# Optimization experiments

Measured on AMD Instinct MI355X. Metric: run time of the kernel, lower is better.

## Reference

```python
"""Hybrid backbone block for a diffusion / flow-matching generator over latent tokens.

Two trunk layers. Each layer: half-step SwiGLU FFN -> parallel token mixers (multi-scale pooling,
GQA with qk-RMSNorm and 2-D axial rotary, chunked spatial-gating MLP) merged by per-branch sigmoid
gates -> half-step SwiGLU FFN. Every sub-layer is pre-RMSNorm + adaLN (shift, scale, gate) from SiLU(c)
for latent tokens and from SiLU(c_ctx) for context tokens. Context tokens share the trunk weights and
form an un-noised prefix: they read only context tokens; latent tokens read all context keys in attention.

Inputs:  x (BATCH, SEQ, D_MODEL), c (BATCH, D_MODEL), ctx (BATCH, CTX_LEN, D_MODEL), c_ctx (D_MODEL,)
         plus per-layer weights stacked on a leading DEPTH axis.
Output:  (BATCH, SEQ, D_MODEL) latent stream after the final RMSNorm.
"""
import jax, jax.numpy as jnp
from jax import lax

D_MODEL = 1024
BATCH = 16
SEQ = 2048
DEPTH = 2

GRID_W = 64
CTX_LEN = 256
N_HEADS = 8
N_KV_HEADS = 2
HEAD_DIM = 64
ATTN_WIDTH = N_HEADS * HEAD_DIM
KV_WIDTH = N_KV_HEADS * HEAD_DIM
Q_BLOCK = 128
ROPE_THETA = 10000.0
POOL_WINDOWS = (2, 4, 8, 16)
POOL_GROUPS = 4
POOL_GROUP_DIM = 64
POOL_WIDTH = POOL_GROUPS * POOL_GROUP_DIM
SGU_GROUPS = 4
SGU_GROUP_DIM = 64
SGU_WIDTH = SGU_GROUPS * SGU_GROUP_DIM
CHUNK = 128
N_BRANCHES = 3
D_FF = 2816
EPS = 1e-6
N_MOD = 9
OFF_Q = 0
OFF_K = OFF_Q + ATTN_WIDTH
OFF_V = OFF_K + KV_WIDTH
OFF_POOL = OFF_V + KV_WIDTH
OFF_SGU = OFF_POOL + POOL_WIDTH
OFF_GATE = OFF_SGU + 2 * SGU_WIDTH
IN_COLS = OFF_GATE + N_BRANCHES * D_MODEL


def rms_norm(x, g):
    xf = x.astype(jnp.float32)
    y = xf * lax.rsqrt(jnp.mean(xf * xf, axis=-1, keepdims=True) + EPS)
    return (y * g.astype(jnp.float32)).astype(x.dtype)


def modulate(x, g, shift, scale):
    return rms_norm(x, g) * (1 + scale) + shift


def adaln(cond, w, b):
    mod = jax.nn.silu(cond) @ w + b
    return jnp.split(mod[..., None, :], N_MOD, axis=-1)


def swiglu(x, w13, w2):
    a, b = jnp.split(x @ w13, 2, axis=-1)
    return (jax.nn.silu(a) * b) @ w2


def split_cols(p):
    return (p[..., OFF_Q:OFF_K], p[..., OFF_K:OFF_V], p[..., OFF_V:OFF_POOL],
            p[..., OFF_POOL:OFF_SGU], p[..., OFF_SGU:OFF_GATE], p[..., OFF_GATE:IN_COLS])


def axial_rope_tables(L):
    rows = L // GRID_W
    row = jnp.broadcast_to(jnp.arange(rows, dtype=jnp.int32)[:, None], (rows, GRID_W)).reshape(-1)
    col = jnp.broadcast_to(jnp.arange(GRID_W, dtype=jnp.int32)[None, :], (rows, GRID_W)).reshape(-1)
    half = HEAD_DIM // 2
    inv_freq = ROPE_THETA ** (-jnp.arange(0, half, 2, dtype=jnp.float32) / half)
    ang = jnp.stack([row.astype(jnp.float32)[:, None] * inv_freq[None, :],
                     col.astype(jnp.float32)[:, None] * inv_freq[None, :]])
    return jnp.cos(ang), jnp.sin(ang)


def rope_1d(x, cos, sin):
    cos = cos.astype(x.dtype)[None, :, None, :]
    sin = sin.astype(x.dtype)[None, :, None, :]
    x1, x2 = jnp.split(x, 2, axis=-1)
    return jnp.concatenate([x1 * cos - x2 * sin, x2 * cos + x1 * sin], axis=-1)


def apply_axial_rope(x, cos, sin):
    xr, xc = jnp.split(x, 2, axis=-1)
    return jnp.concatenate([rope_1d(xr, cos[0], sin[0]), rope_1d(xc, cos[1], sin[1])], axis=-1)


def gqa_softmax(q, k, v):
    s = jnp.einsum('bqkgd,bskd->bkgqs', q, k).astype(jnp.float32) * (HEAD_DIM ** -0.5)
    p = jax.nn.softmax(s, axis=-1).astype(v.dtype)
    return jnp.einsum('bkgqs,bskd->bqkgd', p, v)


def latent_attention(q, k_lat, v_lat, k_ctx, v_ctx):
    B, L = q.shape[0], q.shape[1]
    G = N_HEADS // N_KV_HEADS
    k_all = jnp.concatenate([k_lat, k_ctx], axis=1)
    v_all = jnp.concatenate([v_lat, v_ctx], axis=1)
    nblk = L // Q_BLOCK
    qb = q.reshape(B, nblk, Q_BLOCK, N_KV_HEADS, G, HEAD_DIM).transpose(1, 0, 2, 3, 4, 5)
    out = lax.map(lambda qblk: gqa_softmax(qblk, k_all, v_all), qb)
    return out.transpose(1, 0, 2, 3, 4, 5).reshape(B, L, ATTN_WIDTH)


def context_attention(q, k, v):
    B, C = q.shape[0], q.shape[1]
    G = N_HEADS // N_KV_HEADS
    out = gqa_softmax(q.reshape(B, C, N_KV_HEADS, G, HEAD_DIM), k, v)
    return out.reshape(B, C, ATTN_WIDTH)


def pool_mix(x, w, scale):
    B, L = x.shape[0], x.shape[1]
    xg = x.reshape(B, L, POOL_GROUPS, POOL_GROUP_DIM)
    xf = xg.astype(jnp.float32)
    cs = jnp.concatenate([jnp.zeros((B, 1, POOL_GROUPS, POOL_GROUP_DIM), jnp.float32),
                          jnp.cumsum(xf, axis=1)], axis=1)
    t = jnp.arange(L, dtype=jnp.int32)
    means = []
    for gi, win in enumerate(POOL_WINDOWS):
        lo = jnp.clip(t - win // 2, 0, L)
        hi = jnp.clip(t + win // 2, 0, L)
        cnt = (hi - lo).astype(jnp.float32)[None, :, None]
        means.append((cs[:, hi, gi] - cs[:, lo, gi]) / cnt)
    pooled = (jnp.stack(means, axis=2) - xf).astype(x.dtype)
    y = jnp.einsum('blgc,gcd->blgd', pooled, w).reshape(B, L, POOL_WIDTH)
    return y * scale


def sgu_mix(uv, norm_g, w_s, b_s):
    B, L = uv.shape[0], uv.shape[1]
    u, v = jnp.split(jax.nn.gelu(uv), 2, axis=-1)
    v = rms_norm(v, norm_g)
    vc = v.reshape(B, L // CHUNK, CHUNK, SGU_GROUPS, SGU_GROUP_DIM)
    s = jnp.einsum('gts,bnsgc->bntgc', w_s, vc) + b_s.T[None, None, :, :, None]
    return u * s.reshape(B, L, SGU_WIDTH)


def merge_branches(pool_out, attn_out, sgu_out, gate_logits, w_br_pool, w_br_attn, w_br_sgu, w_out):
    g = jax.nn.sigmoid(gate_logits)
    merged = (g[..., :D_MODEL] * (pool_out @ w_br_pool)
              + g[..., D_MODEL:2 * D_MODEL] * (attn_out @ w_br_attn)
              + g[..., 2 * D_MODEL:] * (sgu_out @ w_br_sgu))
    return merged @ w_out


def setup_inputs(seed: int = 0) -> dict:
    key = jax.random.key(seed)
    ks = jax.random.split(key, 26)
    f32 = jnp.float32

    def nrm(k, shape, scale):
        return jax.random.normal(k, shape, f32) * scale

    def gain(k, shape):
        return 1.0 + 0.05 * jax.random.normal(k, shape, f32)

    D = D_MODEL
    return {
        'x': nrm(ks[0], (BATCH, SEQ, D), 1.0),
        'c': nrm(ks[1], (BATCH, D), 1.0),
        'ctx': nrm(ks[2], (BATCH, CTX_LEN, D), 1.0),
        'c_ctx': nrm(ks[3], (D,), 1.0),
        'w_ada': nrm(ks[4], (DEPTH, D, N_MOD * D), 0.5 * D ** -0.5),
        'b_ada': nrm(ks[5], (DEPTH, N_MOD * D), 0.02),
        'norm_ffn1': gain(ks[6], (DEPTH, D)),
        'ffn1_w13': nrm(ks[7], (DEPTH, D, 2 * D_FF), D ** -0.5),
        'ffn1_w2': nrm(ks[8], (DEPTH, D_FF, D), D_FF ** -0.5),
        'norm_mix': gain(ks[9], (DEPTH, D)),
        'w_in': nrm(ks[10], (DEPTH, D, IN_COLS), D ** -0.5),
        'q_norm': gain(ks[11], (DEPTH, HEAD_DIM)),
        'k_norm': gain(ks[12], (DEPTH, HEAD_DIM)),
        'pool_w': nrm(ks[13], (DEPTH, POOL_GROUPS, POOL_GROUP_DIM, POOL_GROUP_DIM), POOL_GROUP_DIM ** -0.5),
        'pool_scale': gain(ks[14], (DEPTH, POOL_WIDTH)),
        'sgu_norm': gain(ks[15], (DEPTH, SGU_WIDTH)),
        'sgu_w': nrm(ks[16], (DEPTH, SGU_GROUPS, CHUNK, CHUNK), CHUNK ** -0.5),
        'sgu_b': 1.0 + nrm(ks[17], (DEPTH, SGU_GROUPS, CHUNK), 0.02),
        'w_br_pool': nrm(ks[18], (DEPTH, POOL_WIDTH, D), POOL_WIDTH ** -0.5),
        'w_br_attn': nrm(ks[19], (DEPTH, ATTN_WIDTH, D), ATTN_WIDTH ** -0.5),
        'w_br_sgu': nrm(ks[20], (DEPTH, SGU_WIDTH, D), SGU_WIDTH ** -0.5),
        'w_out': nrm(ks[21], (DEPTH, D, D), D ** -0.5),
        'norm_ffn2': gain(ks[22], (DEPTH, D)),
        'ffn2_w13': nrm(ks[23], (DEPTH, D, 2 * D_FF), D ** -0.5),
        'ffn2_w2': nrm(ks[24], (DEPTH, D_FF, D), D_FF ** -0.5),
        'final_norm': gain(ks[25], (D,)),
    }


def reference(x, c, ctx, c_ctx, w_ada, b_ada, norm_ffn1, ffn1_w13, ffn1_w2, norm_mix, w_in,
              q_norm, k_norm, pool_w, pool_scale, sgu_norm, sgu_w, sgu_b, w_br_pool, w_br_attn,
              w_br_sgu, w_out, norm_ffn2, ffn2_w13, ffn2_w2, final_norm):
    B, L = x.shape[0], x.shape[1]
    C = ctx.shape[1]
    cos, sin = axial_rope_tables(L)
    h, hc = x, ctx
    for l in range(DEPTH):
        last = l == DEPTH - 1
        m = adaln(c, w_ada[l], b_ada[l])
        mc = adaln(c_ctx, w_ada[l], b_ada[l])

        h = h + 0.5 * m[2] * swiglu(modulate(h, norm_ffn1[l], m[0], m[1]), ffn1_w13[l], ffn1_w2[l])
        hc = hc + 0.5 * mc[2] * swiglu(modulate(hc, norm_ffn1[l], mc[0], mc[1]), ffn1_w13[l], ffn1_w2[l])

        hn = modulate(h, norm_mix[l], m[3], m[4])
        hnc = modulate(hc, norm_mix[l], mc[3], mc[4])
        q, k, v, pool_in, sgu_in, gate_logits = split_cols(hn @ w_in[l])
        q = apply_axial_rope(rms_norm(q.reshape(B, L, N_HEADS, HEAD_DIM), q_norm[l]), cos, sin)
        k = apply_axial_rope(rms_norm(k.reshape(B, L, N_KV_HEADS, HEAD_DIM), k_norm[l]), cos, sin)
        v = v.reshape(B, L, N_KV_HEADS, HEAD_DIM)
        if last:
            kv_c = hnc @ w_in[l][:, OFF_K:OFF_POOL]
            k_c, v_c = kv_c[..., :KV_WIDTH], kv_c[..., KV_WIDTH:]
        else:
            q_c, k_c, v_c, pool_c, sgu_c, gate_c = split_cols(hnc @ w_in[l])
        k_c = rms_norm(k_c.reshape(B, C, N_KV_HEADS, HEAD_DIM), k_norm[l])
        v_c = v_c.reshape(B, C, N_KV_HEADS, HEAD_DIM)

        attn = latent_attention(q, k, v, k_c, v_c)
        out = merge_branches(pool_mix(pool_in, pool_w[l], pool_scale[l]), attn,
                             sgu_mix(sgu_in, sgu_norm[l], sgu_w[l], sgu_b[l]), gate_logits,
                             w_br_pool[l], w_br_attn[l], w_br_sgu[l], w_out[l])
        h = h + m[5] * out

        if not last:
            q_c = rms_norm(q_c.reshape(B, C, N_HEADS, HEAD_DIM), q_norm[l])
            attn_c = context_attention(q_c, k_c, v_c)
            out_c = merge_branches(pool_mix(pool_c, pool_w[l], pool_scale[l]), attn_c,
                                   sgu_mix(sgu_c, sgu_norm[l], sgu_w[l], sgu_b[l]), gate_c,
                                   w_br_pool[l], w_br_attn[l], w_br_sgu[l], w_out[l])
            hc = hc + mc[5] * out_c
            hc = hc + 0.5 * mc[8] * swiglu(modulate(hc, norm_ffn2[l], mc[6], mc[7]), ffn2_w13[l], ffn2_w2[l])

        h = h + 0.5 * m[8] * swiglu(modulate(h, norm_ffn2[l], m[6], m[7]), ffn2_w13[l], ffn2_w2[l])
    return rms_norm(h, final_norm)
```

## Files before the change

### kernel.hip

```cpp
#include <hip/hip_runtime.h>
#include <hip/hip_cooperative_groups.h>
#include <cstdio>
#include <cstdint>
namespace cg = cooperative_groups;

#ifndef REPEAT_MASK
#define REPEAT_MASK 0
#endif
#ifndef EXTRA_BAR
#define EXTRA_BAR 0
#endif
#ifndef MK_ONE_LAUNCH
#define MK_ONE_LAUNCH 1
#endif

#define LAS __attribute__((address_space(3)))
typedef unsigned short bf16_t;
typedef short bf16x8 __attribute__((ext_vector_type(8)));
typedef float f32x4 __attribute__((ext_vector_type(4)));
typedef float f32x16 __attribute__((ext_vector_type(16)));
typedef unsigned u32x4 __attribute__((ext_vector_type(4)));
typedef unsigned u32x2 __attribute__((ext_vector_type(2)));
typedef float f32x2_t __attribute__((ext_vector_type(2)));
typedef __bf16 bf16x2_t __attribute__((ext_vector_type(2)));

constexpr int DM = 1024, NBATCH = 16, SEQ = 2048, CTXL = 256;
constexpr int TL = NBATCH * SEQ;
constexpr int TC = NBATCH * CTXL;
constexpr int TT = TL + TC;
constexpr int DFF = 2816, NIN = 4608, NPC = 1536, NGC = 3072, NMOD = 9 * DM;
constexpr int KVPOS = SEQ + CTXL;
constexpr float EPS = 1e-6f;
constexpr float QSCALE = 0.125f * 1.4426950408889634f;

constexpr size_t MiB = 1u << 20;
constexpr size_t al256(size_t x) { return (x + 255) & ~(size_t)255; }
constexpr size_t SZ_W13 = (size_t)2 * DFF * DM * 2, SZ_W2 = (size_t)DM * DFF * 2, SZ_WIN = (size_t)NIN * DM * 2, SZ_WSQ = (size_t)DM * DM * 2;
constexpr size_t WS_W13A = 0;
constexpr size_t WS_W2A = WS_W13A + SZ_W13;
constexpr size_t WS_WIN = WS_W2A + SZ_W2;
constexpr size_t WS_WCAT = WS_WIN + SZ_WIN;
constexpr size_t WS_WOUT = WS_WCAT + SZ_WSQ;
constexpr size_t WS_W13B = WS_WOUT + SZ_WSQ;
constexpr size_t WS_W2B = WS_W13B + SZ_W13;
constexpr size_t WS_SGUW = WS_W2B + SZ_W2;
constexpr size_t WS_MOD = al256(WS_SGUW + 4 * 128 * 128 * 2);
constexpr size_t WS_B13A = al256(WS_MOD + (size_t)2 * 17 * NMOD * 4);
constexpr size_t WS_BIN = al256(WS_B13A + (size_t)17 * 2 * DFF * 4);
constexpr size_t WS_B13B = al256(WS_BIN + (size_t)17 * NIN * 4);
constexpr size_t WS_SSQ = al256(WS_B13B + (size_t)17 * 2 * DFF * 4);
constexpr size_t WS_ROPE = al256(WS_SSQ + (size_t)7 * TT * 4);
constexpr size_t WS_HCTX = al256(WS_ROPE + (size_t)SEQ * 32 * 8);
constexpr size_t WS_AP = al256(WS_HCTX + (size_t)TC * DM * 4);
constexpr size_t WS_KB = al256(WS_AP + (size_t)TT * DM * 2);
constexpr size_t WS_VT = al256(WS_KB + (size_t)TT * 128 * 2);
constexpr size_t WS_P = al256(WS_VT + (size_t)NBATCH * 2 * 64 * KVPOS * 2);
constexpr size_t WS_G = al256(WS_P + (size_t)TT * NPC * 2);
constexpr size_t WS_CTL = al256(WS_G + (size_t)TT * NGC * 2);
constexpr size_t WS_END = WS_CTL + 16384;

constexpr int LDS_BYTES = 147456;
constexpr int NPHASES = 23;

__device__ __forceinline__ unsigned cvtpk(float lo, float hi) { f32x2_t v = {lo, hi}; bf16x2_t b = __builtin_convertvector(v, bf16x2_t); return __builtin_bit_cast(unsigned, b); }
__device__ __forceinline__ float bflo(unsigned u) { return __uint_as_float(u << 16); }
__device__ __forceinline__ float bfhi(unsigned u) { return __uint_as_float(u & 0xffff0000u); }
__device__ __forceinline__ float fexp(float x) { return __builtin_amdgcn_exp2f(x * 1.4426950408889634f); }
__device__ __forceinline__ float frcp(float x) { return __builtin_amdgcn_rcpf(x); }
__device__ __forceinline__ float sigm(float x) { return frcp(1.f + fexp(-x)); }
__device__ __forceinline__ float gelu_t(float x) { const float z = 0.7978845608028654f * (x + 0.044715f * x * x * x); return x * frcp(1.f + fexp(-2.f * z)); }
#define LDS_WAIT() asm volatile("s_waitcnt lgkmcnt(0)" ::: "memory")
__device__ __forceinline__ uintptr_t uni64(uintptr_t v) { const unsigned lo = __builtin_amdgcn_readfirstlane((unsigned)v), hi = __builtin_amdgcn_readfirstlane((unsigned)(v >> 32)); return ((uintptr_t)hi << 32) | lo; }

namespace pg8 {
constexpr int BM = 256, BK = 64, HALF = 128, HTB = HALF * BK * 2, STAGE_BYTES = 8 * HTB, NXCD = 8, WGM = 8;
__device__ __forceinline__ int lds_byte(int r, int c) { const int st = (r >> 4) * 2 + (c >> 5), rr = r & 15, cc = c & 31, ob = rr * 64 + cc * 2; return st * 1024 + (ob ^ (((ob >> 9) & 1) << 5)); }
__device__ __forceinline__ void stage_rc(int b, int& R, int& C) { const int st = b / 1024, sb = b % 1024, swz = sb ^ (((sb >> 9) & 1) << 5); R = (st >> 1) * 16 + swz / 64; C = (st & 1) * 32 + (swz % 64) / 2; }
__device__ __forceinline__ int perm32(int rho) { const int n = rho >> 4, i = rho & 15; return 8 * (i >> 2) + 4 * n + (i & 3); }

struct Unit { int pm, pn, k0, nt, tag, te; };

struct TileSched {
    int c, G, nM1, nN1, n1, pn0_1, n2, pm0_2, pn0_2, nb, ntk;
    int sk, P, R, s, e, ttot; float* slots; unsigned* flags; unsigned epoch;
    __device__ __forceinline__ void map_tile(int L, Unit& u) const {
        int wgid; { const int q = n1 / NXCD, r = n1 % NXCD, xcd = L % NXCD, off = L / NXCD; wgid = (xcd < r ? xcd * (q + 1) : r * (q + 1) + (xcd - r) * q) + off; }
        const int nig = WGM * nN1, gid = wgid / nig, fm = gid * WGM, gsz = (nM1 - fm) < WGM ? (nM1 - fm) : WGM;
        u.pm = fm + ((wgid % nig) % gsz); u.pn = pn0_1 + (wgid % nig) / gsz;
    }
    __device__ __forceinline__ bool next(int i, Unit& u) const {
        if (sk) {
            if (i < R) { map_tile(i * G + c, u); u.k0 = 0; u.nt = ntk; u.tag = 0; u.te = 0; return true; }
            const int T = s / P + (i - R), base = T * P;
            const int p0 = (i == R) ? s - base : 0; int p1 = e - base; if (p1 > P) p1 = P;
            if (p1 <= p0) return false;
            map_tile(R * G + T, u);
            u.k0 = p0 * 128; u.nt = 2 * (p1 - p0); u.tag = (p0 > 0) ? 1 : (p1 < P ? 2 : 0); u.te = base + P;
            return true;
        }
        int ti = i, br = 0;
        if (nb == 3) { ti = i / 3; br = i - ti * 3; }
        const int L = ti * G + c;
        if (L < n1) {
            map_tile(L, u);
        } else if (L - n1 < n2) { u.pm = pm0_2 + (L - n1); u.pn = pn0_2; }
        else return false;
        if (nb == 3) { u.k0 = br * 256 + (br >> 1) * 256; u.nt = 4 + 4 * (br & 1); }
        else { u.k0 = 0; u.nt = ntk; }
        u.tag = (nb == 3) ? br : 0; u.te = 0;
        return true;
    }
};
__device__ __forceinline__ TileSched make_sched(int nM1, int nN1, int K) {
    TileSched s; s.c = blockIdx.x; s.G = gridDim.x; s.nM1 = nM1; s.nN1 = nN1; s.n1 = nM1 * nN1; s.pn0_1 = 0; s.n2 = 0; s.pm0_2 = 0; s.pn0_2 = 0; s.nb = 1;
    s.ntk = K / BK; s.sk = 0; s.P = 1; s.R = 0; s.s = 0; s.e = 0; s.ttot = 0; s.slots = nullptr; s.flags = nullptr; s.epoch = 0; return s;
}
__device__ __forceinline__ TileSched make_streamk(int nM1, int nN1, int K, float* slots, unsigned* flags, unsigned epoch) {
    TileSched s = make_sched(nM1, nN1, K);
    s.sk = 1; s.P = K / (2 * BK); s.R = s.n1 / s.G; s.ttot = (s.n1 - s.R * s.G) * s.P;
    s.s = (int)((long long)s.c * s.ttot / s.G); s.e = (int)((long long)(s.c + 1) * s.ttot / s.G);
    s.slots = slots; s.flags = flags; s.epoch = epoch;
    return s;
}

__device__ __forceinline__ int unit_mb(const Unit& u) { return u.pm < 128 ? (u.pm >> 3) : 16; }

struct EpiSwiGLU {
    bf16_t* act; const float* bias; const float* ssq;
    __device__ __forceinline__ void operator()(const f32x4 (&acc)[2][2][4][2], const Unit& u, int wr, int wc, int fr, int fq) const {
        const int mb = unit_mb(u);
        const float* bp = bias + (size_t)mb * (2 * DFF) + u.pn * 256 + wc * 32 + 8 * fq;
        f32x4 ba[2], bb[2];
#pragma unroll
        for (int n = 0; n < 2; ++n) { ba[n] = *(const f32x4*)(bp + 4 * n); bb[n] = *(const f32x4*)(bp + 128 + 4 * n); }
        const int row0 = u.pm * 256 + wr * 64 + fr;
        bf16_t* op = act + (size_t)row0 * DFF + u.pn * 128 + wc * 32 + 8 * fq;
#pragma unroll
        for (int ai = 0; ai < 2; ++ai)
#pragma unroll
            for (int m = 0; m < 4; ++m) {
                const int ro = ai * 128 + m * 16;
                const float r = __builtin_amdgcn_rsqf(ssq[row0 + ro] * (1.f / DM) + EPS);
                f32x4 a0 = acc[ai][0][m][0] * r + ba[0], a1 = acc[ai][0][m][1] * r + ba[1], b0 = acc[ai][1][m][0] * r + bb[0], b1 = acc[ai][1][m][1] * r + bb[1];
                f32x4 o0, o1;
#pragma unroll
                for (int i = 0; i < 4; ++i) { o0[i] = a0[i] * b0[i] * sigm(a0[i]); o1[i] = a1[i] * b1[i] * sigm(a1[i]); }
                u32x4 w; w.x = cvtpk(o0[0], o0[1]); w.y = cvtpk(o0[2], o0[3]); w.z = cvtpk(o1[0], o1[1]); w.w = cvtpk(o1[2], o1[3]);
                *(u32x4*)(op + (size_t)ro * DFF) = w;
            }
    }
};
struct EpiIn {
    bf16_t* P; bf16_t* G; const float* bias; const float* ssq;
    __device__ __forceinline__ void operator()(const f32x4 (&acc)[2][2][4][2], const Unit& u, int wr, int wc, int fr, int fq) const {
        const int mb = unit_mb(u);
        const int colt = u.pn * 256, cw = wc * 32 + 8 * fq;
        const float* bp = bias + (size_t)mb * NIN + colt + cw;
        f32x4 bv[2][2];
#pragma unroll
        for (int bj = 0; bj < 2; ++bj)
#pragma unroll
            for (int n = 0; n < 2; ++n) bv[bj][n] = *(const f32x4*)(bp + bj * 128 + 4 * n);
        const int row0 = u.pm * 256 + wr * 64 + fr;
        const bool gate = u.pn >= 6;
        bf16_t* base = gate ? G + (size_t)row0 * NGC + (colt - NPC) + cw : P + (size_t)row0 * NPC + colt + cw;
        const size_t ld = gate ? NGC : NPC;
#pragma unroll
        for (int ai = 0; ai < 2; ++ai)
#pragma unroll
            for (int m = 0; m < 4; ++m) {
                const int ro = ai * 128 + m * 16;
                const float r = __builtin_amdgcn_rsqf(ssq[row0 + ro] * (1.f / DM) + EPS);
#pragma unroll
                for (int bj = 0; bj < 2; ++bj) {
                    f32x4 v0 = acc[ai][bj][m][0] * r + bv[bj][0], v1 = acc[ai][bj][m][1] * r + bv[bj][1];
                    if (gate) {
#pragma unroll
                        for (int i = 0; i < 4; ++i) { v0[i] = sigm(v0[i]); v1[i] = sigm(v1[i]); }
                    }
                    u32x4 w; w.x = cvtpk(v0[0], v0[1]); w.y = cvtpk(v0[2], v0[3]); w.z = cvtpk(v1[0], v1[1]); w.w = cvtpk(v1[2], v1[3]);
                    *(u32x4*)(base + (size_t)ro * ld + bj * 128) = w;
                }
            }
    }
};
struct EpiRes {
    uintptr_t hin_l, hin_cd, hout_l, hout_cd; const float* gate; float coef; const float* nrm; const float* scl; float* ssq; bf16_t* Ap; int dry;
    __device__ __forceinline__ void operator()(const f32x4 (&acc)[2][2][4][2], const Unit& u, int wr, int wc, int fr, int fq) const {
        const int mb = unit_mb(u);
        const bool lat = u.pm < 128;
        uintptr_t hin_l = this->hin_l, hin_cd = this->hin_cd, hout_l = this->hout_l, hout_cd = this->hout_cd; const float* gate = this->gate; float coef = this->coef;
        const float* nrm = this->nrm; const float* scl = this->scl; float* ssq = this->ssq; bf16_t* Ap = this->Ap;
        hin_l = uni64(hin_l); hin_cd = uni64(hin_cd); hout_l = uni64(hout_l); hout_cd = uni64(hout_cd); gate = (const float*)uni64((uintptr_t)gate); coef = __uint_as_float(__builtin_amdgcn_readfirstlane(__float_as_uint(coef)));
        nrm = (const float*)uni64((uintptr_t)nrm); scl = (const float*)uni64((uintptr_t)scl); ssq = (float*)uni64((uintptr_t)ssq); Ap = (bf16_t*)uni64((uintptr_t)Ap);
        const int col0 = u.pn * 256 + wc * 32 + 8 * fq, row0 = u.pm * 256 + wr * 64 + fr, rowl = lat ? row0 : row0 - TL;
        const float* hi = (const float*)(hin_l + (lat ? (uintptr_t)0 : hin_cd)) + (size_t)rowl * DM + col0;
        float* ho = (float*)(hout_l + (lat ? (uintptr_t)0 : hout_cd)) + (size_t)rowl * DM + col0;
        f32x4 gc[2][2], gs[2][2];
#pragma unroll
        for (int bj = 0; bj < 2; ++bj)
#pragma unroll
            for (int n = 0; n < 2; ++n) {
                gc[bj][n] = *(const f32x4*)(gate + (size_t)mb * NMOD + col0 + 128 * bj + 4 * n) * (dry ? 0.f : coef);
                if (Ap) gs[bj][n] = *(const f32x4*)(nrm + col0 + 128 * bj + 4 * n) * (*(const f32x4*)(scl + (size_t)mb * NMOD + col0 + 128 * bj + 4 * n) + 1.f);
                else gs[bj][n] = (f32x4){0.f, 0.f, 0.f, 0.f};
            }
#pragma unroll
        for (int ai = 0; ai < 2; ++ai)
#pragma unroll
            for (int m = 0; m < 4; ++m) {
                const int ro = ai * 128 + m * 16; const size_t off = (size_t)ro * DM;
                float ss = 0.f;
#pragma unroll
                for (int bj = 0; bj < 2; ++bj) {
                    f32x4 h0 = *(const f32x4*)(hi + off + 128 * bj), h1 = *(const f32x4*)(hi + off + 128 * bj + 4);
                    h0 += gc[bj][0] * acc[ai][bj][m][0]; h1 += gc[bj][1] * acc[ai][bj][m][1];
                    *(f32x4*)(ho + off + 128 * bj) = h0; *(f32x4*)(ho + off + 128 * bj + 4) = h1;
                    ss += (h0[0] * h0[0] + h0[1] * h0[1]) + (h0[2] * h0[2] + h0[3] * h0[3]) + (h1[0] * h1[0] + h1[1] * h1[1]) + (h1[2] * h1[2] + h1[3] * h1[3]);
                    if (Ap) { const f32x4 a0 = h0 * gs[bj][0], a1 = h1 * gs[bj][1];
                        u32x4 w; w.x = cvtpk(a0[0], a0[1]); w.y = cvtpk(a0[2], a0[3]); w.z = cvtpk(a1[0], a1[1]); w.w = cvtpk(a1[2], a1[3]);
                        *(u32x4*)(Ap + (size_t)(row0 + ro) * DM + col0 + 128 * bj) = w; }
                }
                ss += __shfl_xor(ss, 16); ss += __shfl_xor(ss, 32);
                if (fq == 0) atomicAdd(ssq + row0 + ro, dry ? 0.f : ss);
            }
    }
};
struct EpiMerge {
    const bf16_t* G; bf16_t* Mg;
    __device__ __forceinline__ void operator()(const f32x4 (&acc)[2][2][4][2], const Unit& u, int wr, int wc, int fr, int fq) const {
        const int br = u.tag, col0 = u.pn * 256 + wc * 32 + 8 * fq, row0 = u.pm * 256 + wr * 64 + fr;
#pragma unroll
        for (int ai = 0; ai < 2; ++ai)
#pragma unroll
            for (int m = 0; m < 4; ++m) {
                const int row = row0 + ai * 128 + m * 16;
#pragma unroll
                for (int bj = 0; bj < 2; ++bj) {
                    const u32x4 g = *(const u32x4*)(G + (size_t)row * NGC + br * 1024 + col0 + 128 * bj);
                    const f32x4 c0 = acc[ai][bj][m][0], c1 = acc[ai][bj][m][1];
                    f32x4 v0, v1;
                    v0[0] = bflo(g.x) * c0[0]; v0[1] = bfhi(g.x) * c0[1]; v0[2] = bflo(g.y) * c0[2]; v0[3] = bfhi(g.y) * c0[3];
                    v1[0] = bflo(g.z) * c1[0]; v1[1] = bfhi(g.z) * c1[1]; v1[2] = bflo(g.w) * c1[2]; v1[3] = bfhi(g.w) * c1[3];
                    bf16_t* mp = Mg + (size_t)row * DM + col0 + 128 * bj;
                    if (br > 0) {
                        const unsigned long long p0 = __hip_atomic_load((const unsigned long long*)mp, __ATOMIC_RELAXED, __HIP_MEMORY_SCOPE_AGENT);
                        const unsigned long long p1 = __hip_atomic_load((const unsigned long long*)mp + 1, __ATOMIC_RELAXED, __HIP_MEMORY_SCOPE_AGENT);
                        const unsigned a = (unsigned)p0, b = (unsigned)(p0 >> 32), c = (unsigned)p1, d = (unsigned)(p1 >> 32);
                        v0[0] += bflo(a); v0[1] += bfhi(a); v0[2] += bflo(b); v0[3] += bfhi(b);
                        v1[0] += bflo(c); v1[1] += bfhi(c); v1[2] += bflo(d); v1[3] += bfhi(d);
                    }
                    u32x4 w; w.x = cvtpk(v0[0], v0[1]); w.y = cvtpk(v0[2], v0[3]); w.z = cvtpk(v1[0], v1[1]); w.w = cvtpk(v1[2], v1[3]);
                    *(u32x4*)mp = w;
                }
            }
    }
};

template <class Epi>
__device__ __forceinline__ void gemm_phase(const int tid, LAS unsigned char* lds, const bf16_t* Ab, int lda, const bf16_t* Bb, int ldb, const TileSched& S, const Epi& E) {
    const int wid = __builtin_amdgcn_readfirstlane(tid >> 6), lane = tid & 63, wr = wid >> 2, wc = wid & 3, fr = lane & 15, fq = lane >> 4;
    unsigned voffA[2], voffB[2];
#pragma unroll
    for (int i = 0; i < 2; ++i) { int R, C; stage_rc(tid * 16 + i * 8192, R, C); const int Rb = (R & ~31) + perm32(R & 31);
        voffA[i] = (unsigned)(R * lda + C) * 2u; voffB[i] = (unsigned)(Rb * ldb + C) * 2u; }
    const size_t kstep = (size_t)(BK * 2);
    const size_t hsA = (size_t)HALF * lda * 2, hsB = (size_t)HALF * ldb * 2;
    const unsigned ldsw = (unsigned)wid * 1024u;
    const int aoff = lds_byte(wr * 64 + fr, fq * 8), boff = lds_byte(wc * 32 + fr, fq * 8);
#define PG8_SA(b, h) (((b) * 2 + (h)) * HTB)
#define PG8_SB(b, h) ((4 + (b) * 2 + (h)) * HTB)
#define PG8_STAGE(bufoff, gbase, voff) do { _Pragma("unroll") for (int _i = 0; _i < 2; ++_i) \
        __builtin_amdgcn_global_load_lds((const unsigned*)((const char*)(gbase) + (voff)[_i]), (LAS unsigned*)(lds + (bufoff) + ldsw + _i * 8192), 16, 0, 0); } while (0)
#define PG8_LDA(dst, b, h) do { _Pragma("unroll") for (int m = 0; m < 4; ++m) _Pragma("unroll") for (int k = 0; k < 2; ++k) dst[m][k] = *(const LAS bf16x8*)(lds + PG8_SA(b, h) + aoff + m * 2048 + k * 1024); } while (0)
#define PG8_LDB(dst, b, h) do { _Pragma("unroll") for (int n = 0; n < 2; ++n) _Pragma("unroll") for (int k = 0; k < 2; ++k) dst[n][k] = *(const LAS bf16x8*)(lds + PG8_SB(b, h) + boff + n * 2048 + k * 1024); } while (0)
#define PG8_MMA(ai, bj, At, Bt) do { __builtin_amdgcn_s_setprio(1); _Pragma("unroll") for (int m = 0; m < 4; ++m) _Pragma("unroll") for (int n = 0; n < 2; ++n) _Pragma("unroll") for (int k = 0; k < 2; ++k) \
        acc[ai][bj][m][n] = __builtin_amdgcn_mfma_f32_16x16x32_bf16(Bt[n][k], At[m][k], acc[ai][bj][m][n], 0, 0, 0); __builtin_amdgcn_s_setprio(0); } while (0)
#define PG8_WAIT_V(n) asm volatile("s_waitcnt vmcnt(" #n ")" ::: "memory")
#define PG8_WAIT_L(n) asm volatile("s_waitcnt lgkmcnt(" #n ")" ::: "memory")
#define PG8_BAR __builtin_amdgcn_s_barrier()
#define PG8_SCHED __builtin_amdgcn_sched_barrier(0)
    Unit cur, nxt; int ui = 0;
    if (!S.next(0, cur)) return;
    f32x4 acc[2][2][4][2];
#pragma unroll
    for (int a = 0; a < 2; ++a)
#pragma unroll
        for (int b = 0; b < 2; ++b)
#pragma unroll
            for (int m = 0; m < 4; ++m)
#pragma unroll
                for (int n = 0; n < 2; ++n) acc[a][b][m][n] = (f32x4){0.f, 0.f, 0.f, 0.f};
    bf16x8 At[4][2], B0[2][2], B1[2][2];
    const char* cA = (const char*)Ab + (size_t)cur.pm * 2 * hsA + (size_t)cur.k0 * 2; const char* cB = (const char*)Bb + (size_t)cur.pn * 2 * hsB + (size_t)cur.k0 * 2;
    PG8_STAGE(PG8_SB(0, 0), cB, voffB); PG8_STAGE(PG8_SB(0, 1), cB + hsB, voffB); PG8_STAGE(PG8_SA(0, 0), cA, voffA); PG8_STAGE(PG8_SA(0, 1), cA + hsA, voffA);
    if (wr == 1) PG8_BAR;
    PG8_WAIT_V(2); PG8_BAR;
    PG8_STAGE(PG8_SB(1, 0), cB + kstep, voffB); PG8_STAGE(PG8_SA(1, 0), cA + kstep, voffA); PG8_STAGE(PG8_SB(1, 1), cB + hsB + kstep, voffB);
    PG8_WAIT_V(6); PG8_BAR;
    for (;;) {
        const bool has_next = S.next(ui + 1, nxt);
        const char* nA = has_next ? (const char*)Ab + (size_t)nxt.pm * 2 * hsA + (size_t)nxt.k0 * 2 : cA;
        const char* nB = has_next ? (const char*)Bb + (size_t)nxt.pn * 2 * hsB + (size_t)nxt.k0 * 2 : cB;
        const int nt = cur.nt;
        for (int t = 0; t < nt; t += 2) {
            const bool last = (t == nt - 2);
            const char* a1 = cA + (size_t)(t + 1) * kstep;
            const char* a2 = last ? nA : cA + (size_t)(t + 2) * kstep; const char* b2 = last ? nB : cB + (size_t)(t + 2) * kstep;
            const char* a3 = a2 + kstep; const char* b3 = b2 + kstep;
            PG8_LDB(B0, 0, 0); PG8_LDB(B1, 0, 1); PG8_SCHED; PG8_LDA(At, 0, 0); PG8_STAGE(PG8_SA(1, 1), a1 + hsA, voffA);
            PG8_WAIT_V(8); PG8_WAIT_L(0); PG8_BAR; PG8_MMA(0, 0, At, B0); PG8_MMA(0, 1, At, B1); PG8_BAR; PG8_SCHED;
            PG8_LDA(At, 0, 1); PG8_STAGE(PG8_SB(0, 0), b2, voffB); PG8_STAGE(PG8_SB(0, 1), b2 + hsB, voffB); PG8_STAGE(PG8_SA(0, 0), a2, voffA);
            PG8_WAIT_V(8); PG8_WAIT_L(0); PG8_BAR; PG8_MMA(1, 0, At, B0); PG8_MMA(1, 1, At, B1); PG8_BAR; PG8_SCHED;
            PG8_LDB(B0, 1, 0); PG8_LDB(B1, 1, 1); PG8_SCHED; PG8_LDA(At, 1, 0); PG8_STAGE(PG8_SA(0, 1), a2 + hsA, voffA);
            PG8_WAIT_V(8); PG8_WAIT_L(0); PG8_BAR; PG8_MMA(0, 0, At, B0); PG8_MMA(0, 1, At, B1); PG8_BAR; PG8_SCHED;
            PG8_LDA(At, 1, 1); PG8_STAGE(PG8_SB(1, 0), b3, voffB); PG8_STAGE(PG8_SB(1, 1), b3 + hsB, voffB); PG8_STAGE(PG8_SA(1, 0), a3, voffA);
            PG8_WAIT_V(8); PG8_WAIT_L(0); PG8_BAR; PG8_MMA(1, 0, At, B0); PG8_MMA(1, 1, At, B1); PG8_BAR; PG8_SCHED;
        }
        if (wr == 0) PG8_BAR;
        if (S.sk && (cur.tag & 2)) {
            for (int j = S.c + 1; j < S.G; ++j) {
                const int sj = (int)((long long)j * S.ttot / S.G); if (sj >= cur.te) break;
                const int ej = (int)((long long)(j + 1) * S.ttot / S.G); if (ej == sj) continue;
                unsigned* fl = S.flags + j * 8 + wid;
                if (lane == 0) { while (__hip_atomic_load(fl, __ATOMIC_RELAXED, __HIP_MEMORY_SCOPE_AGENT) != S.epoch) __builtin_amdgcn_s_sleep(1); }
                asm volatile("" ::: "memory");
                const unsigned long long* sp = (const unsigned long long*)(S.slots + (size_t)j * 65536 + wid * 8192) + lane; asm volatile("" : "+v"(sp));
#pragma unroll
                for (int a = 0; a < 2; ++a)
#pragma unroll
                    for (int b = 0; b < 2; ++b)
#pragma unroll
                        for (int m = 0; m < 4; ++m) {
#pragma unroll
                            for (int n = 0; n < 2; ++n) {
                                const unsigned long long v0 = __hip_atomic_load(sp, __ATOMIC_RELAXED, __HIP_MEMORY_SCOPE_AGENT), v1 = __hip_atomic_load(sp + 64, __ATOMIC_RELAXED, __HIP_MEMORY_SCOPE_AGENT);
                                acc[a][b][m][n][0] += __uint_as_float((unsigned)v0); acc[a][b][m][n][1] += __uint_as_float((unsigned)(v0 >> 32));
                                acc[a][b][m][n][2] += __uint_as_float((unsigned)v1); acc[a][b][m][n][3] += __uint_as_float((unsigned)(v1 >> 32));
                                sp += 128; }
                            if (m & 1) asm volatile("" : "+v"(sp) :: "memory");
                        }
            }
        }
        if (S.sk && (cur.tag & 1)) {
            unsigned long long* sp = (unsigned long long*)(S.slots + (size_t)S.c * 65536 + wid * 8192) + lane; asm volatile("" : "+v"(sp));
#pragma unroll
            for (int a = 0; a < 2; ++a)
#pragma unroll
                for (int b = 0; b < 2; ++b)
#pragma unroll
                    for (int m = 0; m < 4; ++m)
#pragma unroll
                        for (int n = 0; n < 2; ++n) {
                            const f32x4 v = acc[a][b][m][n];
                            __hip_atomic_store(sp, (unsigned long long)__float_as_uint(v[0]) | ((unsigned long long)__float_as_uint(v[1]) << 32), __ATOMIC_RELAXED, __HIP_MEMORY_SCOPE_AGENT);
                            __hip_atomic_store(sp + 64, (unsigned long long)__float_as_uint(v[2]) | ((unsigned long long)__float_as_uint(v[3]) << 32), __ATOMIC_RELAXED, __HIP_MEMORY_SCOPE_AGENT);
                            sp += 128; asm volatile("" : "+v"(sp)); }
            asm volatile("s_waitcnt vmcnt(0)" ::: "memory");
            if (lane == 0) __hip_atomic_store(S.flags + S.c * 8 + wid, S.epoch, __ATOMIC_RELAXED, __HIP_MEMORY_SCOPE_AGENT);
        } else E(acc, cur, wr, wc, fr, fq);
        if (!has_next) break;
#pragma unroll
        for (int a = 0; a < 2; ++a)
#pragma unroll
            for (int b = 0; b < 2; ++b)
#pragma unroll
                for (int m = 0; m < 4; ++m)
#pragma unroll
                    for (int n = 0; n < 2; ++n) acc[a][b][m][n] = (f32x4){0.f, 0.f, 0.f, 0.f};
        cur = nxt; cA = nA; cB = nB; ++ui;
        if (wr == 1) PG8_BAR;
    }
    PG8_WAIT_V(0);
    PG8_BAR;
#undef PG8_SA
#undef PG8_SB
#undef PG8_STAGE
#undef PG8_LDA
#undef PG8_LDB
#undef PG8_MMA
#undef PG8_WAIT_V
#undef PG8_WAIT_L
#undef PG8_BAR
#undef PG8_SCHED
}
}

struct Args {
    const float* in[26];
    float* out; unsigned char* ws;
    int ph_lo, ph_hi;
};
enum { I_X = 0, I_C, I_CTX, I_CCTX, I_WADA, I_BADA, I_NFFN1, I_F1W13, I_F1W2, I_NMIX, I_WIN, I_QN, I_KN, I_POOLW, I_POOLS, I_SGUN, I_SGUW, I_SGUB,
       I_WBRP, I_WBRA, I_WBRS, I_WOUT, I_NFFN2, I_F2W13, I_F2W2, I_FNORM };

__device__ __forceinline__ float wave_sum(float v) {
#pragma unroll
    for (int o = 1; o < 64; o <<= 1) v += __shfl_xor(v, o);
    return v;
}

__device__ __forceinline__ void tr_item(const float* W, int N, bf16_t* WT, int ldt, int coloff, int mode13, float* scr, int item, int lane) {
    const int nblk = N / 32, kb = item / nblk, nb = item - kb * nblk, k0 = 64 * kb, n0 = 32 * nb;
#pragma unroll 8
    for (int i = 0; i < 32; ++i) { const int kk = 2 * i + (lane >> 5); scr[kk * 33 + (lane & 31)] = W[(size_t)(k0 + kk) * N + n0 + (lane & 31)]; }
    LDS_WAIT();
    int r0 = n0;
    if (mode13) { const int s = n0 / DFF, rem = n0 - s * DFF, t = rem >> 7, j = rem & 127; r0 = 256 * t + 128 * s + j; }
    const int c = lane & 7;
#pragma unroll
    for (int j = 0; j < 4; ++j) { const int n = (lane >> 3) + 8 * j; const float* s = scr + (8 * c) * 33 + n;
        u32x4 o; o.x = cvtpk(s[0 * 33], s[1 * 33]); o.y = cvtpk(s[2 * 33], s[3 * 33]); o.z = cvtpk(s[4 * 33], s[5 * 33]); o.w = cvtpk(s[6 * 33], s[7 * 33]);
        *(u32x4*)(WT + (size_t)(r0 + n) * ldt + coloff + k0 + 8 * c) = o; }
    LDS_WAIT();
}

__device__ __forceinline__ void convert_weights(const int tid, const Args& a, int l, unsigned char* lds) {
    const int lane = tid & 63, wave = tid >> 6;
    float* scr = (float*)(lds + wave * 8704);
    const int gw = blockIdx.x * 8 + wave, NGW = gridDim.x * 8;
    unsigned char* ws = a.ws;
    constexpr int I13 = (DM / 64) * (2 * DFF / 32), I2 = (DFF / 64) * (DM / 32), IIN = (DM / 64) * (NIN / 32), IOUT = (DM / 64) * (DM / 32), IBA = (512 / 64) * (DM / 32), IBS = (256 / 64) * (DM / 32);
    constexpr int NITEMS = 2 * I13 + 2 * I2 + IIN + IOUT + IBA + IBS;
    for (int it = gw; it < NITEMS; it += NGW) {
        int r = it; const float* W; int N; bf16_t* WT; int ldt = DM, coloff = 0, m13 = 0;
        if (r < 2 * I13) { const bool second = r >= I13; r -= second ? I13 : 0; W = a.in[second ? I_F2W13 : I_F1W13] + (size_t)l * DM * 2 * DFF; N = 2 * DFF; WT = (bf16_t*)(ws + (second ? WS_W13B : WS_W13A)); m13 = 1; }
        else if (r < 2 * I13 + 2 * I2) { r -= 2 * I13; const bool second = r >= I2; r -= second ? I2 : 0; W = a.in[second ? I_F2W2 : I_F1W2] + (size_t)l * DFF * DM; N = DM; WT = (bf16_t*)(ws + (second ? WS_W2B : WS_W2A)); ldt = DFF; }
        else if (r < 2 * I13 + 2 * I2 + IIN) { r -= 2 * I13 + 2 * I2; W = a.in[I_WIN] + (size_t)l * DM * NIN; N = NIN; WT = (bf16_t*)(ws + WS_WIN); }
        else if (r < 2 * I13 + 2 * I2 + IIN + IOUT) { r -= 2 * I13 + 2 * I2 + IIN; W = a.in[I_WOUT] + (size_t)l * DM * DM; N = DM; WT = (bf16_t*)(ws + WS_WOUT); }
        else if (r < 2 * I13 + 2 * I2 + IIN + IOUT + IBA) { r -= 2 * I13 + 2 * I2 + IIN + IOUT; W = a.in[I_WBRA] + (size_t)l * 512 * DM; N = DM; WT = (bf16_t*)(ws + WS_WCAT); coloff = 256; }
        else { r -= 2 * I13 + 2 * I2 + IIN + IOUT + IBA; W = a.in[I_WBRS] + (size_t)l * 256 * DM; N = DM; WT = (bf16_t*)(ws + WS_WCAT); coloff = 768; }
        tr_item(W, N, WT, ldt, coloff, m13, scr, r, lane);
    }
    {
        const float* pw = a.in[I_POOLW] + (size_t)l * 4 * 64 * 64; const float* ps = a.in[I_POOLS] + (size_t)l * 256; const float* wb = a.in[I_WBRP] + (size_t)l * 256 * DM;
        bf16_t* wcat = (bf16_t*)(ws + WS_WCAT);
        for (int it = blockIdx.x * 512 + tid; it < 1024 * 32; it += gridDim.x * 512) {
            const int n = it & 1023, kg = it >> 10, g = kg >> 3, c0 = (kg & 7) * 8;
            float s[8];
#pragma unroll
            for (int i = 0; i < 8; ++i) s[i] = 0.f;
            for (int d = 0; d < 64; ++d) {
                const float wv = wb[(size_t)(g * 64 + d) * DM + n] * ps[g * 64 + d];
#pragma unroll
                for (int i = 0; i < 8; ++i) s[i] += pw[(g * 64 + c0 + i) * 64 + d] * wv;
            }
            u32x4 o; o.x = cvtpk(s[0], s[1]); o.y = cvtpk(s[2], s[3]); o.z = cvtpk(s[4], s[5]); o.w = cvtpk(s[6], s[7]);
            *(u32x4*)(wcat + (size_t)n * DM + kg * 8) = o;
        }
    }
    {
        const float* sw = a.in[I_SGUW] + (size_t)l * 4 * 128 * 128; unsigned* dst = (unsigned*)(ws + WS_SGUW);
        for (int it = blockIdx.x * 512 + tid; it < 4 * 128 * 64; it += gridDim.x * 512) dst[it] = cvtpk(sw[2 * it], sw[2 * it + 1]);
    }
}

__device__ __forceinline__ void compute_biases(const int tid, const Args& a, int l, unsigned char* lds) {
    const int lane = tid & 63, wave = tid >> 6;
    float* sh = (float*)lds;
    const float* modl = (const float*)(a.ws + WS_MOD) + (size_t)l * 17 * NMOD;
    const int gw = blockIdx.x * 8 + wave, NGW = gridDim.x * 8;
    for (int j = 0; j < 3; ++j) {
        __syncthreads();
        for (int i = tid; i < 17 * DM; i += 512) sh[i] = modl[(size_t)(i >> 10) * NMOD + (3 * j) * DM + (i & 1023)];
        __syncthreads();
        const bf16_t* Wt = (const bf16_t*)(a.ws + (j == 0 ? WS_W13A : (j == 1 ? WS_WIN : WS_W13B)));
        float* bo = (float*)(a.ws + (j == 0 ? WS_B13A : (j == 1 ? WS_BIN : WS_B13B)));
        const int N = (j == 1) ? NIN : 2 * DFF;
        for (int n = gw; n < N; n += NGW) {
            float w[16];
#pragma unroll
            for (int c = 0; c < 4; ++c) { const u32x2 v = *(const u32x2*)(Wt + (size_t)n * DM + c * 256 + lane * 4); w[4 * c] = bflo(v.x); w[4 * c + 1] = bfhi(v.x); w[4 * c + 2] = bflo(v.y); w[4 * c + 3] = bfhi(v.y); }
            float mine = 0.f;
#pragma unroll 1
            for (int mb = 0; mb < 17; ++mb) {
                float p = 0.f;
#pragma unroll
                for (int c = 0; c < 4; ++c) { const f32x4 s = *(const f32x4*)(sh + mb * DM + c * 256 + lane * 4); p += w[4 * c] * s[0] + w[4 * c + 1] * s[1] + w[4 * c + 2] * s[2] + w[4 * c + 3] * s[3]; }
                p = wave_sum(p);
                if (lane == mb) mine = p;
            }
            if (lane < 17) bo[(size_t)lane * N + n] = mine;
        }
    }
}

__device__ __forceinline__ void post_phase(const int tid, const Args& a, int l, unsigned char* lds) {
    const int lane = tid & 63, wave = tid >> 6;
    unsigned char* ws = a.ws;
    const bf16_t* P = (const bf16_t*)(ws + WS_P);
    bf16_t* Bcat = (bf16_t*)(ws + WS_AP); bf16_t* kbuf = (bf16_t*)(ws + WS_KB); bf16_t* Vt = (bf16_t*)(ws + WS_VT);
    const float* rope = (const float*)(ws + WS_ROPE);
    const float* qn = a.in[I_QN] + l * 64; const float* kn = a.in[I_KN] + l * 64;
    const int nchf = (l == 0) ? 288 : 256;
    const int nSGU = nchf * 2, nPOOL = nchf, nV = 288, nQK = TT / 64, total = nSGU + nPOOL + nV + nQK;
    for (int it = blockIdx.x; it < total; it += gridDim.x) {
        if (it < nSGU + nPOOL + nV) {
            const int ch = it < nSGU ? (it >> 1) : (it < nSGU + nPOOL ? it - nSGU : it - nSGU - nPOOL);
            const bool lat = ch < 256;
            const int b = lat ? (ch >> 4) : ((ch - 256) >> 1), t0 = lat ? (ch & 15) * 128 : ((ch - 256) & 1) * 128, L = lat ? SEQ : CTXL;
            const int Rb = lat ? b * SEQ : TL + b * CTXL, R0 = Rb + t0;
            if (it < nSGU) {
                const int gp = it & 1;
                bf16_t* vT = (bf16_t*)lds;
                bf16_t* Ws = (bf16_t*)(lds + 34816);
                const float* sn = a.in[I_SGUN] + l * 256;
                {
                    const bf16_t* wsrc = (const bf16_t*)(ws + WS_SGUW) + gp * 2 * 128 * 128;
#pragma unroll 4
                    for (int i2 = tid; i2 < 2 * 128 * 16; i2 += 512) { const int r = i2 >> 4, c = i2 & 15; *(u32x4*)(Ws + r * 136 + c * 8) = *(const u32x4*)(wsrc + r * 128 + c * 8); }
                }
#pragma unroll 2
                for (int i2 = tid; i2 < 128 * 32; i2 += 512) { const int l32 = i2 & 31, tok = i2 >> 5;
                    const u32x4 raw = *(const u32x4*)(P + (size_t)(R0 + tok) * NPC + 1280 + l32 * 8);
                    float x[8] = {bflo(raw.x), bfhi(raw.x), bflo(raw.y), bfhi(raw.y), bflo(raw.z), bfhi(raw.z), bflo(raw.w), bfhi(raw.w)};
                    float ss = 0.f;
#pragma unroll
                    for (int i = 0; i < 8; ++i) { x[i] = gelu_t(x[i]); ss += x[i] * x[i]; }
                    ss += __shfl_xor(ss, 1); ss += __shfl_xor(ss, 2); ss += __shfl_xor(ss, 4); ss += __shfl_xor(ss, 8); ss += __shfl_xor(ss, 16);
                    const float rinv = __builtin_amdgcn_rsqf(ss * (1.f / 256.f) + EPS);
                    if ((l32 >> 4) == gp) { const int cl = (l32 & 15) * 8;
#pragma unroll
// ... 380 lines not shown
```

Measured before the change: 5.433 ms.

## Accumulate merge branches in registers instead of bf16 read-modify-write to global

The branch-merge GEMM now keeps the accumulator in registers across the three branch units of a tile. Each partial result is rescaled by the ratio of the current and next branch gate, and only the last branch writes bf16 output. Before, every branch after the first did an atomic load and a store of the merged buffer, with bf16 rounding each time. This removes that global traffic and the repeated rounding. It relies on the three branch units landing consecutively on the same workgroup, and divides by the gate (clamped at 1e-20), which can cost precision when gates are small.

After: 5.407 ms. Within noise of the previous version (-0.5%).

```diff
diff --git a/kernel.hip b/kernel.hip
--- a/kernel.hip
+++ b/kernel.hip
@@ -127,7 +127,7 @@
 
 struct EpiSwiGLU {
     bf16_t* act; const float* bias; const float* ssq;
-    __device__ __forceinline__ void operator()(const f32x4 (&acc)[2][2][4][2], const Unit& u, int wr, int wc, int fr, int fq) const {
+    __device__ __forceinline__ void operator()(f32x4 (&acc)[2][2][4][2], const Unit& u, int wr, int wc, int fr, int fq) const {
         const int mb = unit_mb(u);
         const float* bp = bias + (size_t)mb * (2 * DFF) + u.pn * 256 + wc * 32 + 8 * fq;
         f32x4 ba[2], bb[2];
@@ -152,7 +152,7 @@
 };
 struct EpiIn {
     bf16_t* P; bf16_t* G; const float* bias; const float* ssq;
-    __device__ __forceinline__ void operator()(const f32x4 (&acc)[2][2][4][2], const Unit& u, int wr, int wc, int fr, int fq) const {
+    __device__ __forceinline__ void operator()(f32x4 (&acc)[2][2][4][2], const Unit& u, int wr, int wc, int fr, int fq) const {
         const int mb = unit_mb(u);
         const int colt = u.pn * 256, cw = wc * 32 + 8 * fq;
         const float* bp = bias + (size_t)mb * NIN + colt + cw;
@@ -186,7 +186,7 @@
 };
 struct EpiRes {
     uintptr_t hin_l, hin_cd, hout_l, hout_cd; const float* gate; float coef; const float* nrm; const float* scl; float* ssq; bf16_t* Ap; int dry;
-    __device__ __forceinline__ void operator()(const f32x4 (&acc)[2][2][4][2], const Unit& u, int wr, int wc, int fr, int fq) const {
+    __device__ __forceinline__ void operator()(f32x4 (&acc)[2][2][4][2], const Unit& u, int wr, int wc, int fr, int fq) const {
         const int mb = unit_mb(u);
         const bool lat = u.pm < 128;
         uintptr_t hin_l = this->hin_l, hin_cd = this->hin_cd, hout_l = this->hout_l, hout_cd = this->hout_cd; const float* gate = this->gate; float coef = this->coef;
@@ -228,7 +228,7 @@
 };
 struct EpiMerge {
     const bf16_t* G; bf16_t* Mg;
-    __device__ __forceinline__ void operator()(const f32x4 (&acc)[2][2][4][2], const Unit& u, int wr, int wc, int fr, int fq) const {
+    __device__ __forceinline__ void operator()(f32x4 (&acc)[2][2][4][2], const Unit& u, int wr, int wc, int fr, int fq) const {
         const int br = u.tag, col0 = u.pn * 256 + wc * 32 + 8 * fq, row0 = u.pm * 256 + wr * 64 + fr;
 #pragma unroll
         for (int ai = 0; ai < 2; ++ai)
@@ -237,21 +237,20 @@
                 const int row = row0 + ai * 128 + m * 16;
 #pragma unroll
                 for (int bj = 0; bj < 2; ++bj) {
-                    const u32x4 g = *(const u32x4*)(G + (size_t)row * NGC + br * 1024 + col0 + 128 * bj);
-                    const f32x4 c0 = acc[ai][bj][m][0], c1 = acc[ai][bj][m][1];
-                    f32x4 v0, v1;
-                    v0[0] = bflo(g.x) * c0[0]; v0[1] = bfhi(g.x) * c0[1]; v0[2] = bflo(g.y) * c0[2]; v0[3] = bfhi(g.y) * c0[3];
-                    v1[0] = bflo(g.z) * c1[0]; v1[1] = bfhi(g.z) * c1[1]; v1[2] = bflo(g.w) * c1[2]; v1[3] = bfhi(g.w) * c1[3];
-                    bf16_t* mp = Mg + (size_t)row * DM + col0 + 128 * bj;
-                    if (br > 0) {
-                        const unsigned long long p0 = __hip_atomic_load((const unsigned long long*)mp, __ATOMIC_RELAXED, __HIP_MEMORY_SCOPE_AGENT);
-                        const unsigned long long p1 = __hip_atomic_load((const unsigned long long*)mp + 1, __ATOMIC_RELAXED, __HIP_MEMORY_SCOPE_AGENT);
-                        const unsigned a = (unsigned)p0, b = (unsigned)(p0 >> 32), c = (unsigned)p1, d = (unsigned)(p1 >> 32);
-                        v0[0] += bflo(a); v0[1] += bfhi(a); v0[2] += bflo(b); v0[3] += bfhi(b);
-                        v1[0] += bflo(c); v1[1] += bfhi(c); v1[2] += bflo(d); v1[3] += bfhi(d);
+                    const bf16_t* gp = G + (size_t)row * NGC + br * 1024 + col0 + 128 * bj;
+                    const u32x4 g = *(const u32x4*)gp;
+                    f32x4 s0 = (f32x4){bflo(g.x), bfhi(g.x), bflo(g.y), bfhi(g.y)}, s1 = (f32x4){bflo(g.z), bfhi(g.z), bflo(g.w), bfhi(g.w)};
+                    if (br < 2) {
+                        const u32x4 h = *(const u32x4*)(gp + 1024);
+                        const f32x4 d0 = (f32x4){bflo(h.x), bfhi(h.x), bflo(h.y), bfhi(h.y)}, d1 = (f32x4){bflo(h.z), bfhi(h.z), bflo(h.w), bfhi(h.w)};
+#pragma unroll
+                        for (int i = 0; i < 4; ++i) { s0[i] *= frcp(fmaxf(d0[i], 1e-20f)); s1[i] *= frcp(fmaxf(d1[i], 1e-20f)); }
+                        acc[ai][bj][m][0] *= s0; acc[ai][bj][m][1] *= s1;
+                    } else {
+                        const f32x4 v0 = acc[ai][bj][m][0] * s0, v1 = acc[ai][bj][m][1] * s1;
+                        u32x4 w; w.x = cvtpk(v0[0], v0[1]); w.y = cvtpk(v0[2], v0[3]); w.z = cvtpk(v1[0], v1[1]); w.w = cvtpk(v1[2], v1[3]);
+                        *(u32x4*)(Mg + (size_t)row * DM + col0 + 128 * bj) = w;
                     }
-                    u32x4 w; w.x = cvtpk(v0[0], v0[1]); w.y = cvtpk(v0[2], v0[3]); w.z = cvtpk(v1[0], v1[1]); w.w = cvtpk(v1[2], v1[3]);
-                    *(u32x4*)mp = w;
                 }
             }
     }
@@ -360,6 +359,7 @@
             if (lane == 0) __hip_atomic_store(S.flags + S.c * 8 + wid, S.epoch, __ATOMIC_RELAXED, __HIP_MEMORY_SCOPE_AGENT);
         } else E(acc, cur, wr, wc, fr, fq);
         if (!has_next) break;
+        if (!(S.nb == 3 && nxt.tag != 0)) {
 #pragma unroll
         for (int a = 0; a < 2; ++a)
 #pragma unroll
@@ -368,6 +368,7 @@
                 for (int m = 0; m < 4; ++m)
 #pragma unroll
                     for (int n = 0; n < 2; ++n) acc[a][b][m][n] = (f32x4){0.f, 0.f, 0.f, 0.f};
+        }
         cur = nxt; cA = nA; cB = nB; ++ui;
         if (wr == 1) PG8_BAR;
     }
```
